# Performance work log

Measured on AMD Instinct MI355X. Metric: run time of the kernel, lower is better.

## Reference

```python
import jax, jax.numpy as jnp
from jax import lax
import numpy as np

D_MODEL = 2048
BATCH = 16
SEQ = 256
DEPTH = 4
DEC_BATCH = 2
DEC_SEQ = 2048
PAST_LEN = 256

GRID_W = 64
EPS = 1e-6
ROPE_BASE = 10000.0
Q_BLOCK = 128

MLA_HEADS = 8
QK_NOPE = 128
QK_ROPE = 64
V_HEAD = 128
Q_LORA = 512
KV_LORA = 512
MLA_W = MLA_HEADS * V_HEAD
SGU_CHUNK = 128
SGU_GROUPS = 8
SGU_W = 1024
SGU_GC = SGU_W // SGU_GROUPS
RET_HEADS = 8
RET_DK = 128
RET_DV = 128
RET_W = RET_HEADS * RET_DV
RET_CHUNK = 128
N_BRANCH = 3

IN_SPLITS = (Q_LORA, KV_LORA, QK_ROPE, MLA_W,
             SGU_W, SGU_W, SGU_W,
             RET_HEADS * RET_DK, RET_HEADS * RET_DK, RET_W, RET_W,
             N_BRANCH * D_MODEL)
IN_COLS = sum(IN_SPLITS)


def rms_norm(x, g):
    xf = x.astype(jnp.float32)
    y = xf * lax.rsqrt(jnp.mean(xf * xf, axis=-1, keepdims=True) + EPS)
    return (y * g.astype(jnp.float32)).astype(x.dtype)


def axial_rope(n_tok):
    rows = n_tok // GRID_W
    row = jnp.repeat(jnp.arange(rows, dtype=jnp.float32), GRID_W)
    col = jnp.tile(jnp.arange(GRID_W, dtype=jnp.float32), rows)
    n_freq = QK_ROPE // 4
    inv = ROPE_BASE ** (-jnp.arange(n_freq, dtype=jnp.float32) / n_freq)
    ang_r = (row[:, None] * inv)[:, None, :]
    ang_c = (col[:, None] * inv)[:, None, :]
    return (jnp.cos(ang_r), jnp.sin(ang_r), jnp.cos(ang_c), jnp.sin(ang_c))


def rotate_pairs(x, cos, sin):
    x1, x2 = jnp.split(x, 2, axis=-1)
    return jnp.concatenate([x1 * cos - x2 * sin, x2 * cos + x1 * sin], axis=-1)


def apply_axial_rope(x, rope):
    cr, sr, cc, sc = rope
    xf = x.astype(jnp.float32)
    half = QK_ROPE // 2
    out = jnp.concatenate([rotate_pairs(xf[..., :half], cr, sr),
                           rotate_pairs(xf[..., half:], cc, sc)], axis=-1)
    return out.astype(x.dtype)


def block_attention(q, k, v):
    b, lq, h, dk = q.shape
    scale = dk ** -0.5
    qb = q.reshape(b, lq // Q_BLOCK, Q_BLOCK, h, dk).transpose(1, 0, 2, 3, 4)

    def one(qblk):
        s = jnp.einsum('bqhd,bkhd->bhqk', qblk, k).astype(jnp.float32) * scale
        p = jax.nn.softmax(s, axis=-1).astype(v.dtype)
        return jnp.einsum('bhqk,bkhe->bqhe', p, v)

    o = lax.map(one, qb)
    return o.transpose(1, 0, 2, 3, 4).reshape(b, lq, h, v.shape[-1])


def mla_query(cq, g_q, w_uq, rope):
    b, L, _ = cq.shape
    q = (rms_norm(cq, g_q) @ w_uq).reshape(b, L, MLA_HEADS, QK_NOPE + QK_ROPE)
    if rope is not None:
        q = jnp.concatenate([q[..., :QK_NOPE], apply_axial_rope(q[..., QK_NOPE:], rope)], axis=-1)
    return q


def mla_keys(ckv_n, k_rope, w_ukv):
    b, L, _ = ckv_n.shape
    kv = (ckv_n @ w_ukv).reshape(b, L, MLA_HEADS, QK_NOPE + V_HEAD)
    k = jnp.concatenate([kv[..., :QK_NOPE],
                         jnp.broadcast_to(k_rope[:, :, None, :], (b, L, MLA_HEADS, QK_ROPE))], axis=-1)
    return k, kv[..., QK_NOPE:]


def chunk_sgu(u, v, g_sgu, w_s, b_s):
    b, L, _ = u.shape
    vn = rms_norm(v, g_sgu).reshape(b, L // SGU_CHUNK, SGU_CHUNK, SGU_GROUPS, SGU_GC)
    s = jnp.einsum('gpq,bnqgc->bnpgc', w_s, vn) + b_s[None, None, :, :, None]
    return u * s.reshape(b, L, SGU_W).astype(u.dtype)


def retention_scan(q, k, v, log_g, r0, inclusive):
    b, L, h, _ = q.shape
    C = RET_CHUNK
    n = L // C
    idx = jnp.arange(C, dtype=jnp.float32)
    diff = idx[:, None] - idx[None, :]
    mask = (diff >= 0) if inclusive else (diff > 0)
    dec = jnp.where(mask[None], jnp.exp(jnp.where(mask, diff, 0.0)[None] * log_g[:, None, None]), 0.0)
    xi = jnp.exp((idx[:, None] + 1.0) * log_g[None, :])[None, :, :, None]
    zeta = jnp.exp((C - 1.0 - idx)[:, None] * log_g[None, :])[None, :, :, None]
    g_c = jnp.exp(C * log_g)[None, :, None, None]

    def to_chunks(t):
        return t.reshape(b, n, C, h, t.shape[-1]).transpose(1, 0, 2, 3, 4)

    def step(r, inp):
        qc, kc, vc = inp
        att = jnp.einsum('bihd,bjhd->bhij', qc, kc) * dec[None]
        o = jnp.einsum('bhij,bjhe->bihe', att, vc) + jnp.einsum('bihd,bhde->bihe', qc, r) * xi
        r = g_c * r + jnp.einsum('bjhd,bjhe->bhde', kc * zeta, vc)
        return r, o

    r, o = lax.scan(step, r0, (to_chunks(q), to_chunks(k), to_chunks(v)))
    return o.transpose(1, 0, 2, 3, 4).reshape(b, L, h, v.shape[-1]), r


def bidir_retention(q, k, v, log_g2, r0_f, r0_b):
    o_f, r_f = retention_scan(q, k, v, log_g2[0], r0_f, True)
    flip = lambda t: jnp.flip(t, axis=1)
    o_b, r_b = retention_scan(flip(q), flip(k), flip(v), log_g2[1], r0_b, False)
    return o_f + flip(o_b), r_f, r_b


def head_layer_norm(o, g):
    b, L = o.shape[:2]
    mu = jnp.mean(o, axis=-1, keepdims=True)
    var = jnp.mean(jnp.square(o - mu), axis=-1, keepdims=True)
    y = (o - mu) * lax.rsqrt(var + EPS)
    return y.reshape(b, L, RET_W) * g.astype(jnp.float32)


def layer_forward(x, cond, lw, rope, ctx):
    b, L, _ = x.shape
    mod = jax.nn.silu(cond) @ lw['w_mod'] + lw['b_mod']
    shift, scale, gate = jnp.split(mod[:, None, :], 3, axis=-1)
    h = rms_norm(x, lw['g_pre']) * (1 + scale) + shift
    z = h @ lw['w_in']
    offs = tuple(int(o) for o in np.cumsum(IN_SPLITS)[:-1])
    (cq, ckv_raw, krope, gp_mla, u, v_s, gp_sgu, rq, rk, rv, gp_ret, merge) = jnp.split(z, offs, axis=-1)

    ckv_n = rms_norm(ckv_raw, lw['g_kv'])
    if rope is not None:
        krope = apply_axial_rope(krope[:, :, None, :], rope)[:, :, 0, :]
    q = mla_query(cq, lw['g_q'], lw['w_uq'], rope)
    k, vv = mla_keys(ckv_n, krope, lw['w_ukv'])
    if ctx is not None:
        kc, vc = mla_keys(ctx[0], ctx[1], lw['w_ukv'])
        k = jnp.concatenate([kc, k], axis=1)
        vv = jnp.concatenate([vc, vv], axis=1)
    o_mla = block_attention(q, k, vv).reshape(b, L, MLA_W)

    o_sgu = chunk_sgu(u, v_s, lw['g_sgu'], lw['w_sgu'], lw['b_sgu'])

    log_g2 = jax.nn.log_sigmoid(lw['ret_decay'].astype(jnp.float32))
    rqf = rq.reshape(b, L, RET_HEADS, RET_DK).astype(jnp.float32)
    rkf = rk.reshape(b, L, RET_HEADS, RET_DK).astype(jnp.float32) * (RET_DK ** -0.5)
    rvf = rv.reshape(b, L, RET_HEADS, RET_DV).astype(jnp.float32)
    if ctx is None:
        r0_f = jnp.zeros((b, RET_HEADS, RET_DK, RET_DV), jnp.float32)
        r0_b = r0_f
    else:
        r0_f = ctx[2].astype(jnp.float32)
        r0_b = ctx[3].astype(jnp.float32)
    o_ret, r_f, r_b = bidir_retention(rqf, rkf, rvf, log_g2, r0_f, r0_b)
    o_ret = head_layer_norm(o_ret, lw['g_ret']).astype(x.dtype)

    y_mla = (jax.nn.silu(gp_mla) * o_mla) @ lw['w_br_mla']
    y_sgu = (jax.nn.silu(gp_sgu) * o_sgu) @ lw['w_br_sgu']
    y_ret = (jax.nn.silu(gp_ret) * o_ret) @ lw['w_br_ret']
    m_mla, m_sgu, m_ret = jnp.split(jax.nn.sigmoid(merge), N_BRANCH, axis=-1)
    y = (m_mla * y_mla + m_sgu * y_sgu + m_ret * y_ret) @ lw['w_out']
    x = x + gate * rms_norm(y, lw['g_post'])
    return x, (ckv_n, krope, r_f.astype(x.dtype), r_b.astype(x.dtype))


def setup_inputs(seed: int = 0) -> dict:
    key = jax.random.key(seed)
    ks = jax.random.split(key, 25)
    f32 = jnp.float32
    nrm = lambda k, shape, s: jax.random.normal(k, shape, f32) * s
    heads = jnp.arange(RET_HEADS, dtype=f32)
    one_minus = 2.0 ** (-5.0 - heads)
    decay_logit = jnp.log1p(-one_minus) - jnp.log(one_minus)
    return {
        "x_prompt": nrm(ks[0], (BATCH, SEQ, D_MODEL), 1.0),
        "x_sample": nrm(ks[1], (DEC_BATCH, DEC_SEQ, D_MODEL), 1.0),
        "cache_ckv": nrm(ks[2], (DEC_BATCH, DEPTH, PAST_LEN, KV_LORA), 1.0),
        "cache_krope": nrm(ks[3], (DEC_BATCH, DEPTH, PAST_LEN, QK_ROPE), 1.0),
        "state_ret": nrm(ks[4], (DEC_BATCH, DEPTH, 2, RET_HEADS, RET_DK, RET_DV), 0.5),
        "c": nrm(ks[5], (DEC_BATCH, D_MODEL), 1.0),
        "c_ctx": nrm(ks[6], (D_MODEL,), 1.0),
        "w_mod": nrm(ks[7], (DEPTH, D_MODEL, 3 * D_MODEL), 0.5 * D_MODEL ** -0.5),
        "b_mod": nrm(ks[8], (DEPTH, 3 * D_MODEL), 0.01),
        "g_pre": 1.0 + nrm(ks[9], (DEPTH, D_MODEL), 0.1),
        "g_post": 1.0 + nrm(ks[10], (DEPTH, D_MODEL), 0.1),
        "w_in": nrm(ks[11], (DEPTH, D_MODEL, IN_COLS), D_MODEL ** -0.5),
        "g_q": 1.0 + nrm(ks[12], (DEPTH, Q_LORA), 0.1),
        "g_kv": 1.0 + nrm(ks[13], (DEPTH, KV_LORA), 0.1),
        "w_uq": nrm(ks[14], (DEPTH, Q_LORA, MLA_HEADS * (QK_NOPE + QK_ROPE)), Q_LORA ** -0.5),
        "w_ukv": nrm(ks[15], (DEPTH, KV_LORA, MLA_HEADS * (QK_NOPE + V_HEAD)), KV_LORA ** -0.5),
        "g_sgu": 1.0 + nrm(ks[16], (DEPTH, SGU_W), 0.1),
        "w_sgu": nrm(ks[17], (DEPTH, SGU_GROUPS, SGU_CHUNK, SGU_CHUNK), SGU_CHUNK ** -0.5),
        "b_sgu": nrm(ks[18], (DEPTH, SGU_CHUNK, SGU_GROUPS), 0.1),
        "ret_decay": decay_logit[None, None, :] + nrm(ks[19], (DEPTH, 2, RET_HEADS), 0.1),
        "g_ret": 1.0 + nrm(ks[20], (DEPTH, RET_W), 0.1),
        "w_br_mla": nrm(ks[21], (DEPTH, MLA_W, D_MODEL), MLA_W ** -0.5),
        "w_br_sgu": nrm(ks[22], (DEPTH, SGU_W, D_MODEL), SGU_W ** -0.5),
        "w_br_ret": nrm(ks[23], (DEPTH, RET_W, D_MODEL), RET_W ** -0.5),
        "w_out": nrm(ks[24], (DEPTH, D_MODEL, D_MODEL), D_MODEL ** -0.5),
    }


def reference(x_prompt, x_sample, cache_ckv, cache_krope, state_ret, c, c_ctx,
              w_mod, b_mod, g_pre, g_post, w_in, g_q, g_kv, w_uq, w_ukv,
              g_sgu, w_sgu, b_sgu, ret_decay, g_ret, w_br_mla, w_br_sgu, w_br_ret, w_out):
    def layer_weights(l):
        return dict(w_mod=w_mod[l], b_mod=b_mod[l], g_pre=g_pre[l], g_post=g_post[l], w_in=w_in[l],
                    g_q=g_q[l], g_kv=g_kv[l], w_uq=w_uq[l], w_ukv=w_ukv[l], g_sgu=g_sgu[l],
                    w_sgu=w_sgu[l], b_sgu=b_sgu[l], ret_decay=ret_decay[l], g_ret=g_ret[l],
                    w_br_mla=w_br_mla[l], w_br_sgu=w_br_sgu[l], w_br_ret=w_br_ret[l], w_out=w_out[l])

    y_prompt = x_prompt
    ckvs, kropes, rets = [], [], []
    for l in range(DEPTH):
        y_prompt, (ckv_n, kr, r_f, r_b) = layer_forward(y_prompt, c_ctx[None, :], layer_weights(l), None, None)
        ckvs.append(ckv_n)
        kropes.append(kr)
        rets.append(jnp.stack([r_f, r_b], axis=1))
    new_ckv = jnp.stack(ckvs, axis=1)
    new_krope = jnp.stack(kropes, axis=1)
    new_ret = jnp.stack(rets, axis=1)

    rope = axial_rope(x_sample.shape[1])
    y_sample = x_sample
    for l in range(DEPTH):
        ctx = (cache_ckv[:, l], cache_krope[:, l], state_ret[:, l, 0], state_ret[:, l, 1])
        y_sample, _ = layer_forward(y_sample, c, layer_weights(l), rope, ctx)

    return (y_prompt, y_sample, new_ckv, new_krope, new_ret)
```

## Files before the change

### kernel.hip

```cpp
#define MK_MULTI 0
#define RPTM 0
#include <hip/hip_runtime.h>
#include <hip/hip_cooperative_groups.h>
#include <cstdio>
namespace cg = cooperative_groups;

#define LAS __attribute__((address_space(3)))
typedef unsigned short bf16_t;
typedef short bf16x8 __attribute__((ext_vector_type(8)));
typedef float f32x4 __attribute__((ext_vector_type(4)));
typedef float f32x16 __attribute__((ext_vector_type(16)));
typedef unsigned u32x4 __attribute__((ext_vector_type(4)));
typedef unsigned u32x2 __attribute__((ext_vector_type(2)));

constexpr int NTHREADS = 512;
constexpr int LDS_BYTES = 147456;
constexpr int T = 8192, DM = 2048, ZW = 15616, NL = 4, INC = 15424;
constexpr float EPSN = 1e-6f;
constexpr int Z_CQ = 0, Z_CKV = 512, Z_GPM = 1024, Z_U = 2048, Z_VS = 3072, Z_GPS = 4096, Z_RQ = 5120, Z_RK = 6144, Z_RV = 7168, Z_GPR = 8192, Z_MRG = 9216, Z_KR = 15360;
constexpr size_t OUT_YP = 0, OUT_YS = 8388608, OUT_CKV = 16777216, OUT_KR = 25165824, OUT_RET = 26214400;

constexpr size_t O_WIN = 0,                         S_WIN = (size_t)NL * ZW * 2048 * 2;
constexpr size_t O_WUQ = O_WIN + S_WIN,             S_WUQ = (size_t)NL * 1536 * 512 * 2;
constexpr size_t O_WKG = O_WUQ + S_WUQ,             S_WK = (size_t)NL * 1024 * 512 * 2;
constexpr size_t O_WVG = O_WKG + S_WK;
constexpr size_t O_WKP = O_WVG + S_WK;
constexpr size_t O_WVP = O_WKP + S_WK;
constexpr size_t O_WBR = O_WVP + S_WK,              S_WBR = (size_t)NL * 3 * 2048 * 1024 * 2;
constexpr size_t O_WOUT = O_WBR + S_WBR,            S_WOUT = (size_t)NL * 2048 * 2048 * 2;
constexpr size_t O_CKVC = O_WOUT + S_WOUT,          S_CKVC = (size_t)NL * 512 * 512 * 2;
// ... 152 lines not shown
#define XB_XSUB(j)  (1280 + 64 * (j))
#define XB_XGEN(j)  (2304 + 64 * (j))
#define XB_TOP      3328
#define XB_TOPGEN   3392
#define XCD_BAR_WORDS 3456
#define XB_SPIN_CAP (1u << 22)
__device__ __forceinline__ unsigned xb_ld(unsigned* p)              { return __hip_atomic_load(p, __ATOMIC_RELAXED, __HIP_MEMORY_SCOPE_AGENT); }
__device__ __forceinline__ unsigned xb_add(unsigned* p, unsigned v) { return __hip_atomic_fetch_add(p, v, __ATOMIC_RELAXED, __HIP_MEMORY_SCOPE_AGENT); }
__device__ __forceinline__ unsigned xb_xcc_id() { return (unsigned)__builtin_amdgcn_s_getreg((3 << 11) | 20) & 0xFu; }
#define XB_SPIN(cond, bar) do { unsigned _sp = 0; while (cond) { __builtin_amdgcn_s_sleep(1); \
    if ((++_sp & 255u) == 0u) { if (xb_ld(&(bar)[XB_TMO])) break; if (_sp > XB_SPIN_CAP) { atomicAdd(&(bar)[XB_TMO], 1u); break; } } } } while (0)
struct XcdBarrier { unsigned* bar; unsigned x; volatile LAS unsigned* st; };
__device__ __forceinline__ XcdBarrier xcd_barrier_post(unsigned* bar, volatile LAS unsigned* st) {
    XcdBarrier b; b.bar = bar; b.x = xb_xcc_id(); b.st = st;
    if (threadIdx.x == 0) (void)xb_add(&bar[XB_XCNT(b.x)], 1u);
    return b;
}
__device__ __forceinline__ void xcd_barrier_complete(unsigned* bar, unsigned x, unsigned& nloc, unsigned& nx) {
    const unsigned G = gridDim.x * gridDim.y * gridDim.z;
    unsigned sum, cnt, mine, sp = 0u;
    for (;;) {
        sum = 0u; cnt = 0u; mine = 0u;
#pragma unroll
        for (unsigned j = 0; j < 16; ++j) { const unsigned c = xb_ld(&bar[XB_XCNT(j)]); sum += c; cnt += (c > 0u) ? 1u : 0u; mine = (j == x) ? c : mine; }
        if (sum == G) break;
        __builtin_amdgcn_s_sleep(1);
        if ((++sp & 255u) == 0u) { if (xb_ld(&bar[XB_TMO])) break; if (sp > XB_SPIN_CAP) { atomicAdd(&bar[XB_TMO], 1u); break; } }
    }
    nloc = mine > 0u ? mine : 1u; nx = cnt > 0u ? cnt : 1u;
}
__device__ __forceinline__ void xcd_barrier(const XcdBarrier& b) {
    asm volatile("s_waitcnt vmcnt(0)" ::: "memory");
    __syncthreads();
    if (threadIdx.x == 0) {
        unsigned* bar = b.bar;
        __builtin_amdgcn_s_waitcnt(0);
        unsigned nloc = b.st[0], nx = b.st[1];
        if (nloc == 0u) { xcd_barrier_complete(bar, b.x, nloc, nx); b.st[0] = nloc; b.st[1] = nx; }
        const unsigned old = xb_add(&bar[XB_XSUB(b.x)], 1u);
        const unsigned gen = old / nloc;
        if (old + 1u == (gen + 1u) * nloc) {
            __builtin_amdgcn_fence(__ATOMIC_RELEASE, "agent");
            asm volatile("s_waitcnt vmcnt(0)" ::: "memory");
            const unsigned og = xb_add(&bar[XB_TOP], 1u);
            const unsigned tg = og / nx;
            if (og + 1u == (tg + 1u) * nx) xb_add(&bar[XB_TOPGEN], 1u);
            else XB_SPIN(xb_ld(&bar[XB_TOPGEN]) == tg, bar);
            __builtin_amdgcn_fence(__ATOMIC_ACQUIRE, "agent");
            xb_add(&bar[XB_XGEN(b.x)], 1u);
            asm volatile("s_waitcnt vmcnt(0)" ::: "memory");
        } else {
            XB_SPIN(xb_ld(&bar[XB_XGEN(b.x)]) == gen, bar);
            __builtin_amdgcn_fence(__ATOMIC_ACQUIRE, "agent");
            asm volatile("s_waitcnt vmcnt(0)" ::: "memory");
        }
    }
    __syncthreads();
}
using pg8::Unit;
typedef const unsigned long long __attribute__((address_space(4)))* CPtr64;
struct InTab { CPtr64 p; __device__ __forceinline__ const float* operator[](int i) const { return (const float*)p[i]; } };
struct Ctx {
    unsigned char* ws; float* out; InTab in;
    int G, c, tid;
};
#define WSP(T_, off) ((T_*)(X.ws + (off)))

struct SchedZ {
    const char* h; const char* w; int G, c;
    __device__ __forceinline__ bool next(int i, Unit& u) const {
        const long Lx = (long)i * G + c; if (Lx >= 32 * 61) return false;
        int pm, pn; pg8::tile_order((int)Lx, 32, 61, pm, pn);
        const char* hp = h + (size_t)pm * 256 * 2048 * 2; const char* wp = w + (size_t)pn * 256 * 2048 * 2;
        const bool sw = (pn >= 12 && pn < 16) || (pn >= 28 && pn < 32);
        u.pm = pm; u.pn = pn; u.kind = sw ? 1 : 0; u.aux = 0; u.a = sw ? wp : hp; u.b = sw ? hp : wp; return true;
    }
};
struct EpiZ {
    bf16_t* z; bf16_t* vsT; bf16_t* rvT; float* rss; bool doss;
    __device__ __forceinline__ void operator()(AccRef acc, const Unit& u, int wr, int wc, int fr, int fq) const {
        if (u.kind == 0) {
            const int pn = u.pn;
            const int act = (pn >= 36 && pn < 60) ? 2 : ((pn >= 4 && pn < 8) || (pn >= 16 && pn < 20) || (pn >= 32 && pn < 36)) ? 1 : (pn >= 24 && pn < 28) ? 3 : 0;
            const int row0 = u.pm * 256 + wr * 64 + fr, col0 = pn * 256 + wc * 32 + 8 * fq;
// ... 264 lines not shown
    LAS float* red = (LAS float*)(lds + 69632 + 24576);
    __syncthreads();
    for (int i = tid; i < 3 * 2048; i += NTHREADS) { const int cidx = i >> 11, k = i & 2047; const float v = cidx == 0 ? X.in[6][k] : X.in[5][(cidx - 1) * 2048 + k]; sl[i] = silu_f(v); }
    __syncthreads();
    for (int un = X.c; un < NL * 192; un += X.G) {
        const int l = un / 192, col0 = (un % 192) * 32, kg = tid >> 3, c4 = tid & 7;
        const float* wp = X.in[7] + (size_t)l * 2048 * 6144 + col0 + 4 * c4;
        f32x4 a0 = {0.f, 0.f, 0.f, 0.f}, a1 = a0, a2 = a0;
#pragma unroll 8
        for (int k = kg; k < 2048; k += 64) { const f32x4 w = *(const f32x4*)(wp + (size_t)k * 6144); a0 += w * sl[k]; a1 += w * sl[2048 + k]; a2 += w * sl[4096 + k]; }
        LAS float* rp = red + (kg * 8 + c4) * 12;
#pragma unroll
        for (int j = 0; j < 4; ++j) { rp[j] = a0[j]; rp[4 + j] = a1[j]; rp[8 + j] = a2[j]; }
        __syncthreads();
        if (tid < 96) { const int cc = tid / 12, jj = tid % 12; float s = 0.f; for (int g = 0; g < 64; ++g) s += red[(g * 8 + cc) * 12 + jj];
            const int cidx = jj >> 2, col = col0 + 4 * cc + (jj & 3); WSP(float, O_MOD)[((size_t)l * 3 + cidx) * 6144 + col] = s + X.in[8][l * 6144 + col]; }
        __syncthreads();
    }
}

__device__ __forceinline__ void phase_rows(const Ctx& X, int l, bool upd, int ln) {
    const int tid = X.tid, lane = tid & 63, wave = tid >> 6;
    const float* mod = WSP(float, O_MOD);
    for (int row = X.c * 8 + wave; row < T; row += X.G * 8) {
        const int cidx = row < 4096 ? 0 : 1 + ((row - 4096) >> 11);
        const float* xsrc = (upd && l > 0) || (!upd && ln > 0) ? WSP(float, O_X) + (size_t)row * DM : (row < 4096 ? X.in[0] + (size_t)row * DM : X.in[1] + (size_t)(row - 4096) * DM);
        f32x4 v[8];
#pragma unroll
        for (int j = 0; j < 8; ++j) v[j] = *(const f32x4*)(xsrc + j * 256 + lane * 4);
        if (upd) {
            const float ri = rsqrtf(WSP(float, O_RSS)[3 * T + row] * (1.f / 2048.f) + EPSN);
            const float* yp = WSP(float, O_Y) + (size_t)row * DM; const float* gate = mod + ((size_t)l * 3 + cidx) * 6144 + 4096; const float* gp = X.in[10] + l * 2048;
            float* xdst = (l == NL - 1) ? X.out + (row < 4096 ? OUT_YP + (size_t)row * DM : OUT_YS + (size_t)(row - 4096) * DM) : WSP(float, O_X) + (size_t)row * DM;
#pragma unroll
            for (int j = 0; j < 8; ++j) { const int c = j * 256 + lane * 4; const f32x4 y = *(const f32x4*)(yp + c), g = *(const f32x4*)(gate + c), gg = *(const f32x4*)(gp + c);
                v[j] += g * (y * ri) * gg; *(f32x4*)(xdst + c) = v[j]; }
        }
        if (ln < NL) {
            float ss = 0.f;
#pragma unroll
            for (int j = 0; j < 8; ++j) ss += v[j][0] * v[j][0] + v[j][1] * v[j][1] + v[j][2] * v[j][2] + v[j][3] * v[j][3];
            ss = wave_sum(ss); const float ri = rsqrtf(ss * (1.f / 2048.f) + EPSN);
            const float* sh = mod + ((size_t)ln * 3 + cidx) * 6144; const float* sc = sh + 2048; const float* gp = X.in[9] + ln * 2048;
            bf16_t* hp = WSP(bf16_t, O_H) + (size_t)row * DM;
#pragma unroll
            for (int j = 0; j < 8; ++j) { const int c = j * 256 + lane * 4; const f32x4 s = *(const f32x4*)(sc + c), b = *(const f32x4*)(sh + c), g = *(const f32x4*)(gp + c);
                const f32x4 hv = v[j] * ri * g * (s + 1.f) + b; u32x2 w; w.x = cvt_pk(hv[0], hv[1]); w.y = cvt_pk(hv[2], hv[3]); *(u32x2*)(hp + c) = w; }
        }
    }
}

__device__ __forceinline__ void phase_misc(const Ctx& X, int l) {
    const int tid = X.tid, lane = tid & 63, wave = tid >> 6;
    const bf16_t* z = WSP(bf16_t, O_Z); const float* rope = WSP(float, O_ROPE);
    for (int row = X.c * 8 + wave; row < T; row += X.G * 8) {
        const bf16_t* zr = z + (size_t)row * ZW;
        float kr = bf2f(zr[Z_KR + lane]);
        if (row < 4096) {
            const int b = row >> 8, t = row & 255;
            const float ri = rsqrtf(WSP(float, O_RSS)[T + row] * (1.f / 512.f) + EPSN);
            const u32x4 w = *(const u32x4*)(zr + Z_CKV + lane * 8); const float* g = X.in[13] + l * 512 + lane * 8;
            float* o = X.out + OUT_CKV + (((size_t)b * NL + l) * 256 + t) * 512 + lane * 8;
            f32x4 o0, o1; o0[0] = bflo(w.x) * ri * g[0]; o0[1] = bfhi(w.x) * ri * g[1]; o0[2] = bflo(w.y) * ri * g[2]; o0[3] = bfhi(w.y) * ri * g[3];
            o1[0] = bflo(w.z) * ri * g[4]; o1[1] = bfhi(w.z) * ri * g[5]; o1[2] = bflo(w.w) * ri * g[6]; o1[3] = bfhi(w.w) * ri * g[7];
            *(f32x4*)o = o0; *(f32x4*)(o + 4) = o1;
            X.out[OUT_KR + (((size_t)b * NL + l) * 256 + t) * 64 + lane] = kr;
        } else {
            const int t = (row - 4096) & 2047; const int p = lane < 32 ? (t >> 6) : (t & 63); const int f = lane & 15;
            const float cs = rope[(p * 16 + f) * 2], sn = rope[(p * 16 + f) * 2 + 1];
            const float pr = __shfl_xor(kr, 16);
// ... 177 lines not shown
    mma128(B0, B3, ac, wr, wc, lane);
    LAS float* Os = (LAS float*)(lds + BUFB);
#pragma unroll
    for (int t = 0; t < 2; ++t)
#pragma unroll
        for (int r = 0; r < 16; ++r) { const int i = 32 * wr + crow(r, hi); Os[i * PO + cb + 32 * t] = ao[t][r] + ac[t][r] * exp2f(lgb * (float)(128 - i)); }
    __syncthreads();
    { const int p = tid >> 2, cseg = (tid & 3) * 32; f32x4 v[8]; float s = 0.f;
#pragma unroll
      for (int q = 0; q < 8; ++q) { v[q] = *(const LAS f32x4*)(Os + p * PO + cseg + q * 4); s += v[q][0] + v[q][1] + v[q][2] + v[q][3]; }
      s += __shfl_xor(s, 1); s += __shfl_xor(s, 2); const float mu = s * (1.f / 128.f); float s2 = 0.f;
#pragma unroll
      for (int q = 0; q < 8; ++q) { v[q] = v[q] - mu; s2 += v[q][0] * v[q][0] + v[q][1] * v[q][1] + v[q][2] * v[q][2] + v[q][3] * v[q][3]; }
      s2 += __shfl_xor(s2, 1); s2 += __shfl_xor(s2, 2); const float rs = rsqrtf(s2 * (1.f / 128.f) + EPSN);
      const bf16_t* gp = z + (size_t)(tok0 + p) * ZW + Z_GPR + hd * 128 + cseg; const float* gr = X.in[20] + l * 1024 + hd * 128 + cseg;
      bf16_t* op = WSP(bf16_t, O_AR) + (size_t)(tok0 + p) * 1024 + hd * 128 + cseg;
#pragma unroll
      for (int q = 0; q < 4; ++q) { const u32x4 gg = *(const u32x4*)(gp + q * 8); const f32x4 g0 = *(const f32x4*)(gr + q * 8), g1 = *(const f32x4*)(gr + q * 8 + 4); const f32x4 a = v[2 * q] * rs * g0, b = v[2 * q + 1] * rs * g1;
          u32x4 o; o.x = cvt_pk(a[0] * bflo(gg.x), a[1] * bfhi(gg.x)); o.y = cvt_pk(a[2] * bflo(gg.y), a[3] * bfhi(gg.y)); o.z = cvt_pk(b[0] * bflo(gg.z), b[1] * bfhi(gg.z)); o.w = cvt_pk(b[2] * bflo(gg.w), b[3] * bfhi(gg.w));
          *(u32x4*)(op + q * 8) = o; } }
    __syncthreads();
}
constexpr int KPB = 400;
constexpr int VPB = 144;
constexpr int ATT_KB = 64 * KPB;
constexpr int ATT_BUF = ATT_KB + 128 * VPB;
__device__ __forceinline__ void attn_unit(const Ctx& X, LAS unsigned char* lds, int l, int unit) {
    int tid_ = X.tid; asm volatile("" : "+v"(tid_));
    const int tid = tid_, lane = tid & 63, wave = tid >> 6, qi = lane & 15, g = lane >> 4;
    int tokb, ncache, nnew, hd, qb, bc = 0;
    if (unit < 256) { bc = unit >> 7; hd = (unit >> 4) & 7; qb = unit & 15; tokb = 4096 + bc * 2048; ncache = 256; nnew = 2048; }
    else { const int r = unit - 256; const int s = r >> 4; hd = (r >> 1) & 7; qb = r & 1; tokb = s * 256; ncache = 0; nnew = 256; }
    const int nct = ncache >> 6, ntile = (ncache + nnew) >> 6;
    const bf16_t* KN = WSP(bf16_t, O_KN); const bf16_t* KR = WSP(bf16_t, O_KR); const bf16_t* VT = WSP(bf16_t, O_VT);
    const bf16_t* KC = WSP(bf16_t, O_KC) + (size_t)l * 512 * 1024; const bf16_t* KRC = WSP(bf16_t, O_KRC) + (size_t)l * 512 * 64; const bf16_t* VTC = WSP(bf16_t, O_VTC) + (size_t)l * 1024 * 512;
    const int tokq = tokb + qb * 128 + wave * 16 + qi;
    bf16x8 qf[6];
    { const bf16_t* qp = WSP(bf16_t, O_Q) + (size_t)tokq * 1536 + hd * 192 + g * 8;
#pragma unroll
      for (int s = 0; s < 6; ++s) qf[s] = *(const bf16x8*)(qp + s * 32); }
    u32x4 sk[2], sr, sv[2];
#define ATT_LOAD(j) do { const int _j = (j); const bf16_t *kn_, *kr_, *vt_; size_t ldv_; \
        if (_j < nct) { const int r0 = bc * 256 + _j * 64; kn_ = KC + (size_t)r0 * 1024 + hd * 128; kr_ = KRC + (size_t)r0 * 64; vt_ = VTC + (size_t)(hd * 128) * 512 + r0; ldv_ = 512; } \
        else { const int r0 = tokb + (_j - nct) * 64; kn_ = KN + (size_t)r0 * 1024 + hd * 128; kr_ = KR + (size_t)r0 * 64; vt_ = VT + (size_t)(hd * 128) * T + r0; ldv_ = T; } \
        _Pragma("unroll") for (int i = 0; i < 2; ++i) { const int c = tid + i * NTHREADS; sk[i] = *(const u32x4*)(kn_ + (size_t)(c >> 4) * 1024 + (c & 15) * 8); sv[i] = *(const u32x4*)(vt_ + (size_t)(c >> 3) * ldv_ + (c & 7) * 8); } \
        sr = *(const u32x4*)(kr_ + (size_t)(tid >> 3) * 64 + (tid & 7) * 8); } while (0)
#define ATT_STORE(buf) do { LAS unsigned char* kb_ = lds + (buf) * ATT_BUF; LAS unsigned char* vb_ = kb_ + ATT_KB; \
        _Pragma("unroll") for (int i = 0; i < 2; ++i) { const int c = tid + i * NTHREADS; *(LAS u32x4*)(kb_ + (c >> 4) * KPB + (c & 15) * 16) = sk[i]; *(LAS u32x4*)(vb_ + (c >> 3) * VPB + (c & 7) * 16) = sv[i]; } \
        *(LAS u32x4*)(kb_ + (tid >> 3) * KPB + 256 + (tid & 7) * 16) = sr; } while (0)
    f32x4 O[8];
#pragma unroll
    for (int u = 0; u < 8; ++u) O[u] = (f32x4){0.f, 0.f, 0.f, 0.f};
    float mrun = -INFINITY, lrun = 0.f;
    ATT_LOAD(0); ATT_STORE(0);
    __syncthreads();
    for (int j = 0; j < ntile; ++j) {
        const int buf = j & 1;
        if (j + 1 < ntile) ATT_LOAD(j + 1);
        const LAS unsigned char* kb = lds + buf * ATT_BUF; const LAS unsigned char* vb = kb + ATT_KB;
        f32x4 S[4];
#pragma unroll
        for (int t = 0; t < 4; ++t) { S[t] = (f32x4){0.f, 0.f, 0.f, 0.f};
#pragma unroll
            for (int s = 0; s < 6; ++s) { const bf16x8 a = *(const LAS bf16x8*)(kb + (16 * t + qi) * KPB + (32 * s + 8 * g) * 2);
                S[t] = __builtin_amdgcn_mfma_f32_16x16x32_bf16(a, qf[s], S[t], 0, 0, 0); } }
        float mx = S[0][0];
#pragma unroll
        for (int t = 0; t < 4; ++t)
#pragma unroll
            for (int i = 0; i < 4; ++i) mx = fmaxf(mx, S[t][i]);
        mx = fmaxf(mx, __shfl_xor(mx, 16)); mx = fmaxf(mx, __shfl_xor(mx, 32));
        const float mnew = fmaxf(mrun, mx), alpha = exp2f(mrun - mnew); mrun = mnew;
        float ps = 0.f;
#pragma unroll
        for (int t = 0; t < 4; ++t)
#pragma unroll
            for (int i = 0; i < 4; ++i) { S[t][i] = exp2f(S[t][i] - mnew); ps += S[t][i]; }
        ps += __shfl_xor(ps, 16); ps += __shfl_xor(ps, 32);
        lrun = lrun * alpha + ps;
#pragma unroll
        for (int u = 0; u < 8; ++u) O[u] = O[u] * alpha;
#pragma unroll
        for (int c = 0; c < 2; ++c) {
            u32x4 pw; pw.x = cvt_pk(S[2 * c][0], S[2 * c][1]); pw.y = cvt_pk(S[2 * c][2], S[2 * c][3]); pw.z = cvt_pk(S[2 * c + 1][0], S[2 * c + 1][1]); pw.w = cvt_pk(S[2 * c + 1][2], S[2 * c + 1][3]);
            const bf16x8 pb = __builtin_bit_cast(bf16x8, pw);
#pragma unroll
            for (int u = 0; u < 8; ++u) { const LAS unsigned char* vp = vb + (16 * u + qi) * VPB + (32 * c + 4 * g) * 2;
                const u32x2 lo = *(const LAS u32x2*)vp, hi2 = *(const LAS u32x2*)(vp + 32);
                u32x4 aw; aw.x = lo.x; aw.y = lo.y; aw.z = hi2.x; aw.w = hi2.y;
                O[u] = __builtin_amdgcn_mfma_f32_16x16x32_bf16(__builtin_bit_cast(bf16x8, aw), pb, O[u], 0, 0, 0); } }
        if (j + 1 < ntile) ATT_STORE(buf ^ 1);
        __syncthreads();
    }
    { const float il = 1.f / lrun; const bf16_t* gp = WSP(bf16_t, O_Z) + (size_t)tokq * ZW + Z_GPM + hd * 128 + 4 * g; bf16_t* op = WSP(bf16_t, O_AM) + (size_t)tokq * 1024 + hd * 128 + 4 * g;
#pragma unroll
      for (int u = 0; u < 8; ++u) { const u32x2 gg = *(const u32x2*)(gp + 16 * u); u32x2 o;
          o.x = cvt_pk(O[u][0] * il * bflo(gg.x), O[u][1] * il * bfhi(gg.x)); o.y = cvt_pk(O[u][2] * il * bflo(gg.y), O[u][3] * il * bfhi(gg.y));
          *(u32x2*)(op + 16 * u) = o; } }
#undef ATT_LOAD
#undef ATT_STORE
}
constexpr int NPHASE = 2 + 6 * NL;
#define REOPAQUE(X) do { unsigned long long w_ = (unsigned long long)args.ws, o_ = (unsigned long long)args.out, i_ = (unsigned long long)__builtin_amdgcn_kernarg_segment_ptr(); int t_ = threadIdx.x, c_ = blockIdx.x, g_ = gridDim.x; \
    asm volatile("" : "+s"(w_), "+s"(o_), "+s"(i_), "+v"(t_), "+s"(c_), "+s"(g_)); X.ws = (unsigned char*)w_; X.out = (float*)o_; X.in.p = (CPtr64)i_; X.tid = t_; X.c = c_; X.G = g_; } while (0)
#ifndef RPTM
#define RPTM 0
#endif
#define NREP(k) ((((RPTM) >> (k)) & 1) + 1)
#ifndef PHM
#define PHM 0xffff
#endif
__global__ void __launch_bounds__(NTHREADS, 2) mk_fwd(Args args) {
    extern __shared__ __attribute__((aligned(16))) unsigned char lds_raw[];
    LAS unsigned char* lds = (LAS unsigned char*)lds_raw;
    cg::grid_group grid = cg::this_grid();
    volatile LAS unsigned* bst = (volatile LAS unsigned*)(lds + LDS_BYTES - 64);
    if (threadIdx.x < 16) bst[threadIdx.x] = 0u;
    __syncthreads();
    XcdBarrier xbar = xcd_barrier_post((unsigned*)(args.ws + O_BAR), bst);
    for (int ph = args.ph_lo; ph < args.ph_hi; ++ph) {
        Ctx X; REOPAQUE(X);
        const int tid = X.tid;
        const char* ws = (const char*)X.ws;
        if (ph == 0) { for (int rep = 0; rep < NREP(0); ++rep) if (PHM & 1) phase_prologue(X, lds); }
        else if (ph == 1) { for (int rep = 0; rep < NREP(1); ++rep) {
            SchedC S{ws + O_CKVC, ws + O_WKP, ws + O_WVP, X.G, X.c}; EpiC E{WSP(bf16_t, O_KC), WSP(bf16_t, O_VTC)};
            if (PHM & 2) pg8::gemm_phase(lds, tid, 512, 512, 512, S, E);
            REOPAQUE(X); if (PHM & 4) phase_rows(X, 0, false, 0); }
        } else {
            const int l = (ph - 2) / 6, sp = (ph - 2) % 6;
            if (sp == 0) { for (int rep = 0; rep < NREP(2); ++rep) {
                SchedZ S{ws + O_H, ws + O_WIN + (size_t)l * ZW * 2048 * 2, X.G, X.c}; EpiZ E{WSP(bf16_t, O_Z), WSP(bf16_t, O_VST), WSP(bf16_t, O_RVT), WSP(float, O_RSS), rep == 0};
                if (PHM & 8) pg8::gemm_phase(lds, tid, 2048, 2048, 2048, S, E); }
            } else if (sp == 1) { for (int rep = 0; rep < NREP(3); ++rep) {
                { SchedQK S{ws + O_Z, ws + O_WUQ + (size_t)l * 1536 * 512 * 2, ws + O_WKG + (size_t)l * 1024 * 512 * 2, X.G, X.c}; EpiQK E{WSP(bf16_t, O_Q), WSP(bf16_t, O_KN), WSP(float, O_RSS), WSP(float, O_ROPE)};
                  if (PHM & 16) pg8::gemm_phase(lds, tid, 512, ZW, 512, S, E); }
                { SchedVT S{ws + O_Z, ws + O_WVG + (size_t)l * 1024 * 512 * 2, X.G, X.c}; EpiVT E{WSP(bf16_t, O_VT), WSP(float, O_RSS)};
                  if (PHM & 32) pg8::gemm_phase(lds, tid, 512, 512, ZW, S, E); }
                REOPAQUE(X); if (PHM & 64) phase_misc(X, l);
                REOPAQUE(X);
                for (int it = X.G - 1 - X.c; it < 512; it += X.G) if (PHM & 128) sgu_item(X, lds, l, it);
                REOPAQUE(X);
                for (int it = X.G - 1 - X.c; it < 512; it += X.G) if (PHM & 256) retstate_item(X, lds, l, it); }
            } else if (sp == 2) { for (int rep = 0; rep < NREP(4); ++rep) {
                for (int i = X.c * NTHREADS + tid; i < T; i += X.G * NTHREADS) WSP(float, O_RSS)[3 * T + i] = 0.f;
                for (int it = X.c; it < 512; it += X.G) if (PHM & 512) attn_unit(X, lds, l, it);
                REOPAQUE(X);
                for (int it = X.c; it < 512; it += X.G) if (PHM & 1024) retout_item(X, lds, l, (it < 256) ? 256 + it : it - 256); }
            } else if (sp == 3) { for (int rep = 0; rep < NREP(5); ++rep) {
                SchedBr S{ws + O_AM, ws + O_AS, ws + O_AR, ws + O_WBR + (size_t)l * 3 * 2048 * 1024 * 2, X.G, X.c}; EpiBr E{WSP(bf16_t, O_Z), WSP(bf16_t, O_YMB)};
                if (PHM & 2048) pg8::gemm_phase(lds, tid, 1024, 1024, 1024, S, E); }
            } else if (sp == 4) { for (int rep = 0; rep < NREP(6); ++rep) {
                for (int i = X.c * NTHREADS + tid; i < 3 * T; i += X.G * NTHREADS) WSP(float, O_RSS)[i] = 0.f;
                SchedOut S{ws + O_YMB, ws + O_WOUT + (size_t)l * 2048 * 2048 * 2, X.G, X.c}; EpiOut E{WSP(float, O_Y), WSP(float, O_RSS), rep == 0};
                if (PHM & 4096) pg8::gemm_phase(lds, tid, 2048, 2048, 2048, S, E); }
            } else {
                if (PHM & 8192) phase_rows(X, l, true, l + 1);
            }
        }
        if (ph + 1 < args.ph_hi) { if (ph == 0) { __syncthreads(); grid.sync(); } else xcd_barrier(xbar); }
    }
}

extern "C" void kernel_launch(void* const* d_in, const int* in_sizes, int n_in, void* d_out, int out_size, void* d_ws, size_t ws_size, hipStream_t stream) {
    static int grid = 0;
    if (grid == 0) {
        if (n_in != 25 || ws_size < WS_END) { fprintf(stderr, "kernel_launch: unexpected n_in %d / ws %zu (need %zu)\n", n_in, ws_size, (size_t)WS_END); grid = -1; return; }
        int dev = 0, cus = 0, per_cu = 0;
        (void)hipGetDevice(&dev); (void)hipDeviceGetAttribute(&cus, hipDeviceAttributeMultiprocessorCount, dev);
        (void)hipFuncSetAttribute((const void*)mk_fwd, hipFuncAttributeMaxDynamicSharedMemorySize, LDS_BYTES);
        (void)hipOccupancyMaxActiveBlocksPerMultiprocessor(&per_cu, (const void*)mk_fwd, NTHREADS, LDS_BYTES);
        if (per_cu < 1) { fprintf(stderr, "kernel_launch: occupancy query says %d blocks per CU\n", per_cu); per_cu = 1; }
        grid = cus * per_cu;
    }
    if (grid < 0) return;
    Args a{};
    for (int i = 0; i < 25; ++i) a.in[i] = (const float*)d_in[i];
    a.out = (float*)d_out; a.ws = (unsigned char*)d_ws;
#if MK_MULTI
    for (int ph = 0; ph < NPHASE; ++ph) { a.ph_lo = ph; a.ph_hi = ph + 1; hipLaunchKernelGGL(mk_fwd, dim3(grid), dim3(NTHREADS), LDS_BYTES, stream, a); }
#else
    a.ph_lo = 0; a.ph_hi = NPHASE;
    (void)hipMemsetAsync((unsigned char*)d_ws + O_BAR, 0, 16384, stream);
// ... 6 lines not shown
```

Before: 4.764 ms.

## Widen attention KV tiles, pair rows in norm phase, remap units and address spaces

Attention now processes 128-key tiles per iteration with a single LDS buffer instead of double-buffered 64-key tiles, and uses permlane swap intrinsics and raw exp2 for the softmax reductions. The row-norm phase handles two rows per wave to raise memory-level parallelism. Attention units are permuted across blocks, the VT GEMM schedule is reversed by block index, and pointers are cast to the global address space so the compiler emits global rather than flat loads. The larger single-buffered tiles give up load/compute overlap and add an extra barrier per tile.

```diff
diff --git a/kernel.hip b/kernel.hip
--- a/kernel.hip
+++ b/kernel.hip
@@ -6,6 +6,7 @@
 namespace cg = cooperative_groups;
 
 #define LAS __attribute__((address_space(3)))
+#define GAS __attribute__((address_space(1)))
 typedef unsigned short bf16_t;
 typedef short bf16x8 __attribute__((ext_vector_type(8)));
 typedef float f32x4 __attribute__((ext_vector_type(4)));
@@ -204,7 +205,8 @@
     for (;;) {
         sum = 0u; cnt = 0u; mine = 0u;
 #pragma unroll
-        for (unsigned j = 0; j < 16; ++j) { const unsigned c = xb_ld(&bar[XB_XCNT(j)]); sum += c; cnt += (c > 0u) ? 1u : 0u; mine = (j == x) ? c : mine; }
+        for (unsigned j = 0; j < 16; ++j) { const unsigned c = xb_ld(&bar[XB_XCNT(j)]); sum += c; cnt += (c > 0u) ? 1u : 0u; }
+        mine = xb_ld(&bar[XB_XCNT(x)]);
         if (sum == G) break;
         __builtin_amdgcn_s_sleep(1);
         if ((++sp & 255u) == 0u) { if (xb_ld(&bar[XB_TMO])) break; if (sp > XB_SPIN_CAP) { atomicAdd(&bar[XB_TMO], 1u); break; } }
@@ -241,7 +243,7 @@
 }
 using pg8::Unit;
 typedef const unsigned long long __attribute__((address_space(4)))* CPtr64;
-struct InTab { CPtr64 p; __device__ __forceinline__ const float* operator[](int i) const { return (const float*)p[i]; } };
+struct InTab { CPtr64 p; __device__ __forceinline__ const float* operator[](int i) const { return (const float*)(GAS const float*)p[i]; } };
 struct Ctx {
     unsigned char* ws; float* out; InTab in;
     int G, c, tid;
@@ -552,30 +554,43 @@
 __device__ __forceinline__ void phase_rows(const Ctx& X, int l, bool upd, int ln) {
     const int tid = X.tid, lane = tid & 63, wave = tid >> 6;
     const float* mod = WSP(float, O_MOD);
-    for (int row = X.c * 8 + wave; row < T; row += X.G * 8) {
-        const int cidx = row < 4096 ? 0 : 1 + ((row - 4096) >> 11);
-        const float* xsrc = (upd && l > 0) || (!upd && ln > 0) ? WSP(float, O_X) + (size_t)row * DM : (row < 4096 ? X.in[0] + (size_t)row * DM : X.in[1] + (size_t)(row - 4096) * DM);
-        f32x4 v[8];
-#pragma unroll
-        for (int j = 0; j < 8; ++j) v[j] = *(const f32x4*)(xsrc + j * 256 + lane * 4);
+    for (int row0 = (X.c * 8 + wave) * 2; row0 < T; row0 += X.G * 16) {
+        f32x4 v[2][8];
+#pragma unroll
+        for (int rr = 0; rr < 2; ++rr) { const int row = row0 + rr;
+            const float* xsrc = (upd && l > 0) || (!upd && ln > 0) ? WSP(float, O_X) + (size_t)row * DM : (row < 4096 ? X.in[0] + (size_t)row * DM : X.in[1] + (size_t)(row - 4096) * DM);
+#pragma unroll
+            for (int j = 0; j < 8; ++j) v[rr][j] = *(const f32x4*)(xsrc + j * 256 + lane * 4); }
+        const int cidx = row0 < 4096 ? 0 : 1 + ((row0 - 4096) >> 11);
         if (upd) {
-            const float ri = rsqrtf(WSP(float, O_RSS)[3 * T + row] * (1.f / 2048.f) + EPSN);
-            const float* yp = WSP(float, O_Y) + (size_t)row * DM; const float* gate = mod + ((size_t)l * 3 + cidx) * 6144 + 4096; const float* gp = X.in[10] + l * 2048;
-            float* xdst = (l == NL - 1) ? X.out + (row < 4096 ? OUT_YP + (size_t)row * DM : OUT_YS + (size_t)(row - 4096) * DM) : WSP(float, O_X) + (size_t)row * DM;
-#pragma unroll
-            for (int j = 0; j < 8; ++j) { const int c = j * 256 + lane * 4; const f32x4 y = *(const f32x4*)(yp + c), g = *(const f32x4*)(gate + c), gg = *(const f32x4*)(gp + c);
-                v[j] += g * (y * ri) * gg; *(f32x4*)(xdst + c) = v[j]; }
+            const float* gate = mod + ((size_t)l * 3 + cidx) * 6144 + 4096; const float* gp = X.in[10] + l * 2048;
+#pragma unroll
+            for (int rr = 0; rr < 2; ++rr) { const int row = row0 + rr; const float* yp = WSP(float, O_Y) + (size_t)row * DM;
+                f32x4 y[8];
+#pragma unroll
+                for (int j = 0; j < 8; ++j) y[j] = *(const f32x4*)(yp + j * 256 + lane * 4);
+                const float ri = rsqrtf(WSP(float, O_RSS)[3 * T + row] * (1.f / 2048.f) + EPSN);
+                float* xdst = (l == NL - 1) ? X.out + (row < 4096 ? OUT_YP + (size_t)row * DM : OUT_YS + (size_t)(row - 4096) * DM) : WSP(float, O_X) + (size_t)row * DM;
+#pragma unroll
+                for (int j = 0; j < 8; ++j) { const int c = j * 256 + lane * 4; const f32x4 gg = *(const f32x4*)(gate + c) * *(const f32x4*)(gp + c);
+                    v[rr][j] += gg * (y[j] * ri); *(f32x4*)(xdst + c) = v[rr][j]; }
+                __builtin_amdgcn_sched_barrier(0); }
         }
+        __builtin_amdgcn_sched_barrier(0);
         if (ln < NL) {
-            float ss = 0.f;
-#pragma unroll
-            for (int j = 0; j < 8; ++j) ss += v[j][0] * v[j][0] + v[j][1] * v[j][1] + v[j][2] * v[j][2] + v[j][3] * v[j][3];
-            ss = wave_sum(ss); const float ri = rsqrtf(ss * (1.f / 2048.f) + EPSN);
+            float ss0 = 0.f, ss1 = 0.f;
+#pragma unroll
+            for (int j = 0; j < 8; ++j) { ss0 += v[0][j][0] * v[0][j][0] + v[0][j][1] * v[0][j][1] + v[0][j][2] * v[0][j][2] + v[0][j][3] * v[0][j][3];
+                ss1 += v[1][j][0] * v[1][j][0] + v[1][j][1] * v[1][j][1] + v[1][j][2] * v[1][j][2] + v[1][j][3] * v[1][j][3]; }
+            ss0 = wave_sum(ss0); ss1 = wave_sum(ss1); __builtin_amdgcn_sched_barrier(0); const float ri0 = rsqrtf(ss0 * (1.f / 2048.f) + EPSN), ri1 = rsqrtf(ss1 * (1.f / 2048.f) + EPSN);
             const float* sh = mod + ((size_t)ln * 3 + cidx) * 6144; const float* sc = sh + 2048; const float* gp = X.in[9] + ln * 2048;
-            bf16_t* hp = WSP(bf16_t, O_H) + (size_t)row * DM;
+            bf16_t* hp = WSP(bf16_t, O_H) + (size_t)row0 * DM;
 #pragma unroll
             for (int j = 0; j < 8; ++j) { const int c = j * 256 + lane * 4; const f32x4 s = *(const f32x4*)(sc + c), b = *(const f32x4*)(sh + c), g = *(const f32x4*)(gp + c);
-                const f32x4 hv = v[j] * ri * g * (s + 1.f) + b; u32x2 w; w.x = cvt_pk(hv[0], hv[1]); w.y = cvt_pk(hv[2], hv[3]); *(u32x2*)(hp + c) = w; }
+                const f32x4 gs = g * (s + 1.f);
+                const f32x4 h0 = v[0][j] * ri0 * gs + b, h1 = v[1][j] * ri1 * gs + b;
+                u32x2 w; w.x = cvt_pk(h0[0], h0[1]); w.y = cvt_pk(h0[2], h0[3]); *(u32x2*)(hp + c) = w;
+                w.x = cvt_pk(h1[0], h1[1]); w.y = cvt_pk(h1[2], h1[3]); *(u32x2*)(hp + DM + c) = w; }
         }
     }
 }
@@ -799,16 +814,19 @@
     __syncthreads();
 }
 constexpr int KPB = 400;
-constexpr int VPB = 144;
-constexpr int ATT_KB = 64 * KPB;
-constexpr int ATT_BUF = ATT_KB + 128 * VPB;
+constexpr int VPB = 272;
+constexpr int ATT_KB = 128 * KPB;
+__device__ __forceinline__ float xmax16(float x) { const unsigned u = __float_as_uint(x); auto r = __builtin_amdgcn_permlane16_swap(u, u, false, false); return fmaxf(__uint_as_float(r[0]), __uint_as_float(r[1])); }
+__device__ __forceinline__ float xmax32(float x) { const unsigned u = __float_as_uint(x); auto r = __builtin_amdgcn_permlane32_swap(u, u, false, false); return fmaxf(__uint_as_float(r[0]), __uint_as_float(r[1])); }
+__device__ __forceinline__ float xsum16(float x) { const unsigned u = __float_as_uint(x); auto r = __builtin_amdgcn_permlane16_swap(u, u, false, false); return __uint_as_float(r[0]) + __uint_as_float(r[1]); }
+__device__ __forceinline__ float xsum32(float x) { const unsigned u = __float_as_uint(x); auto r = __builtin_amdgcn_permlane32_swap(u, u, false, false); return __uint_as_float(r[0]) + __uint_as_float(r[1]); }
 __device__ __forceinline__ void attn_unit(const Ctx& X, LAS unsigned char* lds, int l, int unit) {
     int tid_ = X.tid; asm volatile("" : "+v"(tid_));
     const int tid = tid_, lane = tid & 63, wave = tid >> 6, qi = lane & 15, g = lane >> 4;
     int tokb, ncache, nnew, hd, qb, bc = 0;
     if (unit < 256) { bc = unit >> 7; hd = (unit >> 4) & 7; qb = unit & 15; tokb = 4096 + bc * 2048; ncache = 256; nnew = 2048; }
     else { const int r = unit - 256; const int s = r >> 4; hd = (r >> 1) & 7; qb = r & 1; tokb = s * 256; ncache = 0; nnew = 256; }
-    const int nct = ncache >> 6, ntile = (ncache + nnew) >> 6;
+    const int nct = ncache >> 7, ntile = (ncache + nnew) >> 7;
     const bf16_t* KN = WSP(bf16_t, O_KN); const bf16_t* KR = WSP(bf16_t, O_KR); const bf16_t* VT = WSP(bf16_t, O_VT);
     const bf16_t* KC = WSP(bf16_t, O_KC) + (size_t)l * 512 * 1024; const bf16_t* KRC = WSP(bf16_t, O_KRC) + (size_t)l * 512 * 64; const bf16_t* VTC = WSP(bf16_t, O_VTC) + (size_t)l * 1024 * 512;
     const int tokq = tokb + qb * 128 + wave * 16 + qi;
@@ -816,49 +834,48 @@
     { const bf16_t* qp = WSP(bf16_t, O_Q) + (size_t)tokq * 1536 + hd * 192 + g * 8;
 #pragma unroll
       for (int s = 0; s < 6; ++s) qf[s] = *(const bf16x8*)(qp + s * 32); }
-    u32x4 sk[2], sr, sv[2];
+    LAS unsigned char* kb = lds; LAS unsigned char* vb = lds + ATT_KB;
+    u32x4 sk[4], sr[2], sv[4];
 #define ATT_LOAD(j) do { const int _j = (j); const bf16_t *kn_, *kr_, *vt_; size_t ldv_; \
-        if (_j < nct) { const int r0 = bc * 256 + _j * 64; kn_ = KC + (size_t)r0 * 1024 + hd * 128; kr_ = KRC + (size_t)r0 * 64; vt_ = VTC + (size_t)(hd * 128) * 512 + r0; ldv_ = 512; } \
-        else { const int r0 = tokb + (_j - nct) * 64; kn_ = KN + (size_t)r0 * 1024 + hd * 128; kr_ = KR + (size_t)r0 * 64; vt_ = VT + (size_t)(hd * 128) * T + r0; ldv_ = T; } \
-        _Pragma("unroll") for (int i = 0; i < 2; ++i) { const int c = tid + i * NTHREADS; sk[i] = *(const u32x4*)(kn_ + (size_t)(c >> 4) * 1024 + (c & 15) * 8); sv[i] = *(const u32x4*)(vt_ + (size_t)(c >> 3) * ldv_ + (c & 7) * 8); } \
-        sr = *(const u32x4*)(kr_ + (size_t)(tid >> 3) * 64 + (tid & 7) * 8); } while (0)
-#define ATT_STORE(buf) do { LAS unsigned char* kb_ = lds + (buf) * ATT_BUF; LAS unsigned char* vb_ = kb_ + ATT_KB; \
-        _Pragma("unroll") for (int i = 0; i < 2; ++i) { const int c = tid + i * NTHREADS; *(LAS u32x4*)(kb_ + (c >> 4) * KPB + (c & 15) * 16) = sk[i]; *(LAS u32x4*)(vb_ + (c >> 3) * VPB + (c & 7) * 16) = sv[i]; } \
-        *(LAS u32x4*)(kb_ + (tid >> 3) * KPB + 256 + (tid & 7) * 16) = sr; } while (0)
+        if (_j < nct) { const int r0 = bc * 256 + _j * 128; kn_ = KC + (size_t)r0 * 1024 + hd * 128; kr_ = KRC + (size_t)r0 * 64; vt_ = VTC + (size_t)(hd * 128) * 512 + r0; ldv_ = 512; } \
+        else { const int r0 = tokb + (_j - nct) * 128; kn_ = KN + (size_t)r0 * 1024 + hd * 128; kr_ = KR + (size_t)r0 * 64; vt_ = VT + (size_t)(hd * 128) * T + r0; ldv_ = T; } \
+        _Pragma("unroll") for (int i = 0; i < 4; ++i) { const int c = tid + i * NTHREADS; sk[i] = *(const u32x4*)(kn_ + (size_t)(c >> 4) * 1024 + (c & 15) * 8); sv[i] = *(const u32x4*)(vt_ + (size_t)(c >> 4) * ldv_ + (c & 15) * 8); } \
+        _Pragma("unroll") for (int i = 0; i < 2; ++i) { const int c = tid + i * NTHREADS; sr[i] = *(const u32x4*)(kr_ + (size_t)(c >> 3) * 64 + (c & 7) * 8); } } while (0)
+#define ATT_STORE() do { \
+        _Pragma("unroll") for (int i = 0; i < 4; ++i) { const int c = tid + i * NTHREADS; *(LAS u32x4*)(kb + (c >> 4) * KPB + (c & 15) * 16) = sk[i]; *(LAS u32x4*)(vb + (c >> 4) * VPB + (c & 15) * 16) = sv[i]; } \
+        _Pragma("unroll") for (int i = 0; i < 2; ++i) { const int c = tid + i * NTHREADS; *(LAS u32x4*)(kb + (c >> 3) * KPB + 256 + (c & 7) * 16) = sr[i]; } } while (0)
     f32x4 O[8];
 #pragma unroll
     for (int u = 0; u < 8; ++u) O[u] = (f32x4){0.f, 0.f, 0.f, 0.f};
     float mrun = -INFINITY, lrun = 0.f;
-    ATT_LOAD(0); ATT_STORE(0);
+    ATT_LOAD(0); ATT_STORE();
     __syncthreads();
     for (int j = 0; j < ntile; ++j) {
-        const int buf = j & 1;
         if (j + 1 < ntile) ATT_LOAD(j + 1);
-        const LAS unsigned char* kb = lds + buf * ATT_BUF; const LAS unsigned char* vb = kb + ATT_KB;
-        f32x4 S[4];
-#pragma unroll
-        for (int t = 0; t < 4; ++t) { S[t] = (f32x4){0.f, 0.f, 0.f, 0.f};
+        f32x4 S[8];
+#pragma unroll
+        for (int t = 0; t < 8; ++t) { S[t] = (f32x4){0.f, 0.f, 0.f, 0.f};
 #pragma unroll
             for (int s = 0; s < 6; ++s) { const bf16x8 a = *(const LAS bf16x8*)(kb + (16 * t + qi) * KPB + (32 * s + 8 * g) * 2);
                 S[t] = __builtin_amdgcn_mfma_f32_16x16x32_bf16(a, qf[s], S[t], 0, 0, 0); } }
         float mx = S[0][0];
 #pragma unroll
-        for (int t = 0; t < 4; ++t)
+        for (int t = 0; t < 8; ++t)
 #pragma unroll
             for (int i = 0; i < 4; ++i) mx = fmaxf(mx, S[t][i]);
-        mx = fmaxf(mx, __shfl_xor(mx, 16)); mx = fmaxf(mx, __shfl_xor(mx, 32));
-        const float mnew = fmaxf(mrun, mx), alpha = exp2f(mrun - mnew); mrun = mnew;
+        mx = xmax32(xmax16(mx));
+        const float mnew = fmaxf(mrun, mx), alpha = __builtin_amdgcn_exp2f(mrun - mnew); mrun = mnew;
         float ps = 0.f;
 #pragma unroll
-        for (int t = 0; t < 4; ++t)
-#pragma unroll
-            for (int i = 0; i < 4; ++i) { S[t][i] = exp2f(S[t][i] - mnew); ps += S[t][i]; }
-        ps += __shfl_xor(ps, 16); ps += __shfl_xor(ps, 32);
+        for (int t = 0; t < 8; ++t)
+#pragma unroll
+            for (int i = 0; i < 4; ++i) { S[t][i] = __builtin_amdgcn_exp2f(S[t][i] - mnew); ps += S[t][i]; }
+        ps = xsum32(xsum16(ps));
         lrun = lrun * alpha + ps;
 #pragma unroll
         for (int u = 0; u < 8; ++u) O[u] = O[u] * alpha;
 #pragma unroll
-        for (int c = 0; c < 2; ++c) {
+        for (int c = 0; c < 4; ++c) {
             u32x4 pw; pw.x = cvt_pk(S[2 * c][0], S[2 * c][1]); pw.y = cvt_pk(S[2 * c][2], S[2 * c][3]); pw.z = cvt_pk(S[2 * c + 1][0], S[2 * c + 1][1]); pw.w = cvt_pk(S[2 * c + 1][2], S[2 * c + 1][3]);
             const bf16x8 pb = __builtin_bit_cast(bf16x8, pw);
 #pragma unroll
@@ -866,8 +883,8 @@
                 const u32x2 lo = *(const LAS u32x2*)vp, hi2 = *(const LAS u32x2*)(vp + 32);
                 u32x4 aw; aw.x = lo.x; aw.y = lo.y; aw.z = hi2.x; aw.w = hi2.y;
                 O[u] = __builtin_amdgcn_mfma_f32_16x16x32_bf16(__builtin_bit_cast(bf16x8, aw), pb, O[u], 0, 0, 0); } }
-        if (j + 1 < ntile) ATT_STORE(buf ^ 1);
         __syncthreads();
+        if (j + 1 < ntile) { ATT_STORE(); __syncthreads(); }
     }
     { const float il = 1.f / lrun; const bf16_t* gp = WSP(bf16_t, O_Z) + (size_t)tokq * ZW + Z_GPM + hd * 128 + 4 * g; bf16_t* op = WSP(bf16_t, O_AM) + (size_t)tokq * 1024 + hd * 128 + 4 * g;
 #pragma unroll
@@ -879,7 +896,7 @@
 }
 constexpr int NPHASE = 2 + 6 * NL;
 #define REOPAQUE(X) do { unsigned long long w_ = (unsigned long long)args.ws, o_ = (unsigned long long)args.out, i_ = (unsigned long long)__builtin_amdgcn_kernarg_segment_ptr(); int t_ = threadIdx.x, c_ = blockIdx.x, g_ = gridDim.x; \
-    asm volatile("" : "+s"(w_), "+s"(o_), "+s"(i_), "+v"(t_), "+s"(c_), "+s"(g_)); X.ws = (unsigned char*)w_; X.out = (float*)o_; X.in.p = (CPtr64)i_; X.tid = t_; X.c = c_; X.G = g_; } while (0)
+    asm volatile("" : "+s"(w_), "+s"(o_), "+s"(i_), "+v"(t_), "+s"(c_), "+s"(g_)); X.ws = (unsigned char*)(GAS unsigned char*)w_; X.out = (float*)(GAS float*)o_; X.in.p = (CPtr64)i_; X.tid = t_; X.c = c_; X.G = g_; } while (0)
 #ifndef RPTM
 #define RPTM 0
 #endif
@@ -912,7 +929,7 @@
             } else if (sp == 1) { for (int rep = 0; rep < NREP(3); ++rep) {
                 { SchedQK S{ws + O_Z, ws + O_WUQ + (size_t)l * 1536 * 512 * 2, ws + O_WKG + (size_t)l * 1024 * 512 * 2, X.G, X.c}; EpiQK E{WSP(bf16_t, O_Q), WSP(bf16_t, O_KN), WSP(float, O_RSS), WSP(float, O_ROPE)};
                   if (PHM & 16) pg8::gemm_phase(lds, tid, 512, ZW, 512, S, E); }
-                { SchedVT S{ws + O_Z, ws + O_WVG + (size_t)l * 1024 * 512 * 2, X.G, X.c}; EpiVT E{WSP(bf16_t, O_VT), WSP(float, O_RSS)};
+                { SchedVT S{ws + O_Z, ws + O_WVG + (size_t)l * 1024 * 512 * 2, X.G, X.G - 1 - X.c};     EpiVT E{WSP(bf16_t, O_VT), WSP(float, O_RSS)};
                   if (PHM & 32) pg8::gemm_phase(lds, tid, 512, 512, ZW, S, E); }
                 REOPAQUE(X); if (PHM & 64) phase_misc(X, l);
                 REOPAQUE(X);
@@ -921,8 +938,13 @@
                 for (int it = X.G - 1 - X.c; it < 512; it += X.G) if (PHM & 256) retstate_item(X, lds, l, it); }
             } else if (sp == 2) { for (int rep = 0; rep < NREP(4); ++rep) {
                 for (int i = X.c * NTHREADS + tid; i < T; i += X.G * NTHREADS) WSP(float, O_RSS)[3 * T + i] = 0.f;
-                for (int it = X.c; it < 512; it += X.G) if (PHM & 512) attn_unit(X, lds, l, it);
+                for (int r2 = 0; r2 < NREP(7); ++r2)
+                for (int it = X.c; it < 512; it += X.G) if (PHM & 512) {
+                    const int x = it & 7, slot = (it & 255) >> 3;
+                    const int un = it < 256 ? (((x * 2 + (slot >> 4)) << 4) | (slot & 15)) : 256 + (((x * 16 + (slot >> 1)) << 1) | (slot & 1));
+                    attn_unit(X, lds, l, un); }
                 REOPAQUE(X);
+                for (int r2 = 0; r2 < NREP(8); ++r2)
                 for (int it = X.c; it < 512; it += X.G) if (PHM & 1024) retout_item(X, lds, l, (it < 256) ? 256 + it : it - 256); }
             } else if (sp == 3) { for (int rep = 0; rep < NREP(5); ++rep) {
                 SchedBr S{ws + O_AM, ws + O_AS, ws + O_AR, ws + O_WBR + (size_t)l * 3 * 2048 * 1024 * 2, X.G, X.c}; EpiBr E{WSP(bf16_t, O_Z), WSP(bf16_t, O_YMB)};
@@ -935,7 +957,7 @@
                 if (PHM & 8192) phase_rows(X, l, true, l + 1);
             }
         }
-        if (ph + 1 < args.ph_hi) { if (ph == 0) { __syncthreads(); grid.sync(); } else xcd_barrier(xbar); }
+        if (ph + 1 < args.ph_hi) { if (ph == 0) { __syncthreads(); grid.sync(); } else { REOPAQUE(X); xbar.bar = (unsigned*)(X.ws + O_BAR); xcd_barrier(xbar); } }
     }
 }
 
```

Measured after the change: 4.573 ms. -4.0%, faster.
